# Kernel optimization log

Hardware: AMD Instinct MI355X
Metric: run time of the kernel (lower is better)

The kernel has to match this reference:

```python
"""Two layers of a hybrid causal decoder trunk with Hymba-style parallel head groups.

Each layer (x: (BATCH, SEQ, D_MODEL), conditioning c: (BATCH, D_MODEL)):
  1. macaron half-step SwiGLU FFN   x += 1/2 * gate1 * FFN1(adaLN1(RMSNorm(x)))
  2. parallel token mixing          x += gate2 * W_out [A | B | C](adaLN2(RMSNorm(x)) W_in)
       A: stick-breaking attention (4 heads x 64), no positional encoding, strictly causal
       B: LongNet dilated sliding-window attention (4 heads x 64), patterns (128,1),(512,4),(2048,16),
          QK-norm + rotary, patterns merged by their softmax denominators
       C: HGRN2 gated linear recurrence (4 heads, state 128 x 128), per-layer forget lower bound
  3. macaron half-step SwiGLU FFN   x += 1/2 * gate3 * FFN2(adaLN3(RMSNorm(x)))
adaLN: (shift, scale, gate) for the three sub-layers = SiLU(c) W_mod + b_mod.
Output: (BATCH, SEQ, D_MODEL).
"""
import jax, jax.numpy as jnp
from jax import lax

D_MODEL = 1024
BATCH = 2
SEQ = 16384
DEPTH = 2

HEAD_DIM = 64
SB_HEADS = 4
DIL_HEADS = 4
HGRN_HEADS = 4
HGRN_DK = 128
HGRN_DV = 128
SB_WIDTH = SB_HEADS * HEAD_DIM
DIL_WIDTH = DIL_HEADS * HEAD_DIM
HGRN_WIDTH = HGRN_HEADS * HGRN_DV
HGRN_KDIM = HGRN_HEADS * HGRN_DK
MIX_WIDTH = SB_WIDTH + DIL_WIDTH + HGRN_WIDTH
IN_SPLITS = (SB_WIDTH, SB_WIDTH, SB_WIDTH, DIL_WIDTH, DIL_WIDTH, DIL_WIDTH, HGRN_KDIM, HGRN_KDIM, HGRN_WIDTH, HGRN_WIDTH)
IN_WIDTH = 3 * SB_WIDTH + 3 * DIL_WIDTH + 2 * HGRN_KDIM + 2 * HGRN_WIDTH
D_FF = 2816
QBLK = 128
HGRN_CHUNK = 64
DIL_PATTERNS = ((128, 1), (512, 4), (2048, 16))
ROPE_THETA = 10000.0
EPS = 1e-6
LB_FLOOR = 1e-30
NEG_BIG = -1e30
N_MOD = 9
HALF_STEP = 0.5


def _rmsnorm(x):
    xf = x.astype(jnp.float32)
    return (xf * lax.rsqrt(jnp.mean(xf * xf, axis=-1, keepdims=True) + EPS)).astype(x.dtype)


def _split_heads(x, n_heads):
    b, s, w = x.shape
    return x.reshape(b, s, n_heads, w // n_heads).transpose(0, 2, 1, 3)


def _merge_heads(x):
    b, h, s, d = x.shape
    return x.transpose(0, 2, 1, 3).reshape(b, s, h * d)


def _rope(x):
    s, d = x.shape[2], x.shape[3]
    half = d // 2
    inv_freq = ROPE_THETA ** (-jnp.arange(half, dtype=jnp.float32) * 2.0 / d)
    ang = jnp.arange(s, dtype=jnp.float32)[:, None] * inv_freq[None, :]
    cos, sin = jnp.cos(ang), jnp.sin(ang)
    xf = x.astype(jnp.float32)
    x1, x2 = xf[..., :half], xf[..., half:]
    return jnp.concatenate([x1 * cos - x2 * sin, x2 * cos + x1 * sin], axis=-1).astype(x.dtype)


def _swiglu(h, w_gate, w_up, w_down):
    return (jax.nn.silu(h @ w_gate) * (h @ w_up)) @ w_down


def _stick_breaking(q, k, v):
    b, h, s, d = q.shape
    nb = s // QBLK
    qf = q.astype(jnp.float32) * (d ** -0.5)
    kf = k.astype(jnp.float32)
    vf = v.astype(jnp.float32)
    q_blocks = qf.reshape(b, h, nb, QBLK, d).transpose(2, 0, 1, 3, 4)
    starts = jnp.arange(nb, dtype=jnp.int32) * QBLK
    kpos = jnp.arange(s, dtype=jnp.int32)

    def block(args):
        qb, start = args
        z = jnp.einsum('bhqd,bhkd->bhqk', qb, kf)
        qpos = start + jnp.arange(QBLK, dtype=jnp.int32)
        causal = kpos[None, :] < qpos[:, None]
        log_not_beta = jnp.where(causal, jax.nn.log_sigmoid(-z), 0.0)
        tail = lax.cumsum(log_not_beta, axis=3, reverse=True) - log_not_beta
        log_w = jnp.where(causal, jax.nn.log_sigmoid(z) + tail, NEG_BIG)
        w = jnp.exp(log_w)
        return jnp.einsum('bhqk,bhkd->bhqd', w, vf)

    out = lax.map(block, (q_blocks, starts))
    return out.transpose(1, 2, 0, 3, 4).reshape(b, h, s, d)


def _dilated_partial(q, k, v, window, dilation):
    b, h, s, d = q.shape
    steps = window // dilation
    sub_len = -(-s // (QBLK * dilation)) * QBLK
    pad = sub_len * dilation - s
    nb = sub_len // QBLK

    def to_residue(x):
        x = jnp.pad(x.astype(jnp.float32), ((0, 0), (0, 0), (0, pad), (0, 0)))
        x = x.reshape(b, h, sub_len, dilation, d).transpose(0, 1, 3, 2, 4)
        return x.reshape(b, h, dilation, nb, QBLK, d)

    qr, kr, vr = to_residue(q), to_residue(k), to_residue(v)

    def with_prev_block(x):
        prev = jnp.pad(x, ((0, 0), (0, 0), (0, 0), (1, 0), (0, 0), (0, 0)))[:, :, :, :-1]
        return jnp.concatenate([prev, x], axis=4)

    kw, vw = with_prev_block(kr), with_prev_block(vr)
    scores = jnp.einsum('bhrnqd,bhrnkd->bhrnqk', qr, kw)
    a_idx = jnp.arange(QBLK)[:, None]
    k_idx = jnp.arange(2 * QBLK)[None, :]
    dist = a_idx + QBLK - k_idx
    band = (dist >= 0) & (dist <= steps)
    valid = band[None] & ((jnp.arange(nb)[:, None, None] > 0) | (k_idx[None] >= QBLK))
    scores = jnp.where(valid, scores, NEG_BIG)
    mx = jnp.max(scores, axis=-1)
    p = jnp.where(valid, jnp.exp(scores - mx[..., None]), 0.0)
    den = jnp.sum(p, axis=-1)
    num = jnp.einsum('bhrnqk,bhrnkd->bhrnqd', p, vw)

    def back(x):
        x = x.reshape((b, h, dilation, sub_len) + x.shape[5:])
        perm = (0, 1, 3, 2) + tuple(range(4, x.ndim))
        x = x.transpose(perm).reshape((b, h, sub_len * dilation) + x.shape[4:])
        return x[:, :, :s]

    return back(num), back(den), back(mx)


def _dilated_mixture(q, k, v):
    parts = [_dilated_partial(q, k, v, w, r) for (w, r) in DIL_PATTERNS]
    m_all = parts[0][2]
    for _, _, m in parts[1:]:
        m_all = jnp.maximum(m_all, m)
    num = 0.0
    den = 0.0
    for n_i, d_i, m_i in parts:
        scale = jnp.exp(m_i - m_all)
        num = num + n_i * scale[..., None]
        den = den + d_i * scale
    return num / den[..., None]


def _hgrn2_chunkwise(q, k, v, log_f):
    b, h, s, dk = q.shape
    dv = v.shape[-1]
    n = s // HGRN_CHUNK

    def chunks(x):
        return x.astype(jnp.float32).reshape(b, h, n, HGRN_CHUNK, x.shape[-1]).transpose(2, 0, 1, 3, 4)

    qc, kc, vc = chunks(q), chunks(k), chunks(v)
    g_cum = jnp.cumsum(chunks(log_f), axis=3)
    causal = jnp.tril(jnp.ones((HGRN_CHUNK, HGRN_CHUNK), dtype=bool))[:, :, None]

    def step(state, xs):
        qb, kb, vb, gb = xs
        diff = gb[:, :, :, None, :] - gb[:, :, None, :, :]
        decay = jnp.where(causal, jnp.exp(jnp.where(causal, diff, 0.0)), 0.0)
        scores = jnp.einsum('bhtd,bhsd,bhtsd->bhts', qb, kb, decay)
        o = jnp.einsum('bhts,bhsv->bhtv', scores, vb) + jnp.einsum('bhtd,bhdv->bhtv', qb * jnp.exp(gb), state)
        g_last = gb[:, :, -1, :]
        new_state = jnp.exp(g_last)[..., None] * state + jnp.einsum('bhsd,bhsv->bhdv', kb * jnp.exp(g_last[:, :, None, :] - gb), vb)
        return new_state, o

    state0 = jnp.zeros((b, h, dk, dv), jnp.float32)
    _, o = lax.scan(step, state0, (qc, kc, vc, g_cum))
    return o.transpose(1, 2, 0, 3, 4).reshape(b, h, s, dv)


def _hybrid_mixer(h, w_in, w_out, q_norm_g, k_norm_g, hgrn_norm_g, lower_bound):
    dt = h.dtype
    proj = h @ w_in
    offsets = []
    acc = 0
    for wdt in IN_SPLITS[:-1]:
        acc += wdt
        offsets.append(acc)
    qa, ka, va, qd, kd, vd, qh, fh, ih, gh = jnp.split(proj, offsets, axis=-1)

    o_a = _stick_breaking(_split_heads(qa, SB_HEADS), _split_heads(ka, SB_HEADS), _split_heads(va, SB_HEADS))

    qd = _rope(_rmsnorm(_split_heads(qd, DIL_HEADS)) * q_norm_g) * (HEAD_DIM ** -0.5)
    kd = _rope(_rmsnorm(_split_heads(kd, DIL_HEADS)) * k_norm_g)
    o_d = _dilated_mixture(qd, kd, _split_heads(vd, DIL_HEADS))

    lb = lower_bound.reshape(HGRN_HEADS, 1, HGRN_DK).astype(jnp.float32)
    z = _split_heads(fh, HGRN_HEADS).astype(jnp.float32)
    log_f = jnp.logaddexp(jnp.log(jnp.maximum(lb, LB_FLOOR)), jnp.log1p(-lb) + jax.nn.log_sigmoid(z))
    k_h = -jnp.expm1(log_f)
    q_h = jax.nn.silu(_split_heads(qh, HGRN_HEADS))
    o_h = _hgrn2_chunkwise(q_h, k_h, _split_heads(ih, HGRN_HEADS), log_f)
    o_h = _rmsnorm(o_h) * hgrn_norm_g * jax.nn.silu(_split_heads(gh, HGRN_HEADS).astype(jnp.float32))

    y = jnp.concatenate([_merge_heads(o_a).astype(dt), _merge_heads(o_d).astype(dt), _merge_heads(o_h).astype(dt)], axis=-1)
    return y @ w_out


def setup_inputs(seed: int = 0) -> dict:
    key = jax.random.key(seed)
    ks = jax.random.split(key, 16)

    def nrm(k, shape, scale):
        return jax.random.normal(k, shape, jnp.float32) * scale

    return {
        "x": nrm(ks[0], (BATCH, SEQ, D_MODEL), 1.0),
        "c": nrm(ks[1], (BATCH, D_MODEL), 1.0),
        "w_mod": nrm(ks[2], (DEPTH, D_MODEL, N_MOD * D_MODEL), D_MODEL ** -0.5),
        "b_mod": nrm(ks[3], (DEPTH, N_MOD * D_MODEL), 0.02),
        "ffn1_w_gate": nrm(ks[4], (DEPTH, D_MODEL, D_FF), D_MODEL ** -0.5),
        "ffn1_w_up": nrm(ks[5], (DEPTH, D_MODEL, D_FF), D_MODEL ** -0.5),
        "ffn1_w_down": nrm(ks[6], (DEPTH, D_FF, D_MODEL), D_FF ** -0.5),
        "w_in": nrm(ks[7], (DEPTH, D_MODEL, IN_WIDTH), D_MODEL ** -0.5),
        "w_out": nrm(ks[8], (DEPTH, MIX_WIDTH, D_MODEL), MIX_WIDTH ** -0.5),
        "q_norm_g": 1.0 + nrm(ks[9], (DEPTH, HEAD_DIM), 0.02),
        "k_norm_g": 1.0 + nrm(ks[10], (DEPTH, HEAD_DIM), 0.02),
        "hgrn_norm_g": 1.0 + nrm(ks[11], (DEPTH, HGRN_DV), 0.02),
        "hgrn_lb_logits": nrm(ks[12], (DEPTH, HGRN_KDIM), 0.5),
        "ffn2_w_gate": nrm(ks[13], (DEPTH, D_MODEL, D_FF), D_MODEL ** -0.5),
        "ffn2_w_up": nrm(ks[14], (DEPTH, D_MODEL, D_FF), D_MODEL ** -0.5),
        "ffn2_w_down": nrm(ks[15], (DEPTH, D_FF, D_MODEL), D_FF ** -0.5),
    }


def reference(x, c, w_mod, b_mod, ffn1_w_gate, ffn1_w_up, ffn1_w_down, w_in, w_out, q_norm_g, k_norm_g, hgrn_norm_g, hgrn_lb_logits, ffn2_w_gate, ffn2_w_up, ffn2_w_down):
    lb_sm = jax.nn.softmax(hgrn_lb_logits.astype(jnp.float32), axis=0)
    lower_bounds = jnp.clip(jnp.cumsum(lb_sm, axis=0) - lb_sm[0:1], 0.0, 1.0 - EPS)
    for l in range(DEPTH):
        mod = jax.nn.silu(c) @ w_mod[l] + b_mod[l]
        sh1, sc1, g1, sh2, sc2, g2, sh3, sc3, g3 = jnp.split(mod[:, None, :], N_MOD, axis=-1)
        h = _rmsnorm(x) * (1.0 + sc1) + sh1
        x = x + HALF_STEP * g1 * _swiglu(h, ffn1_w_gate[l], ffn1_w_up[l], ffn1_w_down[l])
        h = _rmsnorm(x) * (1.0 + sc2) + sh2
        x = x + g2 * _hybrid_mixer(h, w_in[l], w_out[l], q_norm_g[l], k_norm_g[l], hgrn_norm_g[l], lower_bounds[l])
        h = _rmsnorm(x) * (1.0 + sc3) + sh3
        x = x + HALF_STEP * g3 * _swiglu(h, ffn2_w_gate[l], ffn2_w_up[l], ffn2_w_down[l])
    return x
```

## Files before the change

kernel.hip:

```cpp
#include <hip/hip_runtime.h>
#include <hip/hip_cooperative_groups.h>
#include <cstdio>
#include <cstdint>
namespace cg = cooperative_groups;

typedef unsigned short bf16_t;
typedef short bf16x8 __attribute__((ext_vector_type(8)));
typedef _Float16 f16x8 __attribute__((ext_vector_type(8)));
typedef float f32x2 __attribute__((ext_vector_type(2)));
typedef float f32x4 __attribute__((ext_vector_type(4)));
typedef float f32x16 __attribute__((ext_vector_type(16)));
typedef unsigned u32x2 __attribute__((ext_vector_type(2)));
typedef unsigned u32x4 __attribute__((ext_vector_type(4)));
typedef __bf16 bf16x2_t __attribute__((ext_vector_type(2)));

#define DI __device__ __forceinline__
#define LAS __attribute__((address_space(3)))

constexpr int D_MODEL = 1024, BATCH = 2, SEQ = 16384, DEPTH = 2, D_FF = 2816;
constexpr int M_TOK = BATCH * SEQ;
constexpr int PW = 3584;
constexpr int C_QA = 0, C_KA = 256, C_VA = 512, C_QD = 768, C_KD = 1024, C_VD = 1280, C_QH = 1536, C_FH = 2048, C_IH = 2560, C_GH = 3072;
constexpr int NMOD = 9 * D_MODEL;
constexpr float EPS = 1e-6f;
constexpr float LOG2E = 1.4426950408889634f;
constexpr int NCHUNK = SEQ / 64;

constexpr size_t MiB = 1u << 20;
constexpr size_t W_GU = (size_t)2 * D_FF * D_MODEL * 2;
constexpr size_t W_DN = (size_t)D_MODEL * D_FF * 2;
constexpr size_t W_IN = (size_t)PW * D_MODEL * 2;
constexpr size_t W_OUT = (size_t)D_MODEL * D_MODEL * 2;
constexpr size_t WL_GU1 = 0, WL_DN1 = WL_GU1 + W_GU, WL_IN = WL_DN1 + W_DN, WL_OUT = WL_IN + W_IN, WL_GU2 = WL_OUT + W_OUT, WL_DN2 = WL_GU2 + W_GU, WL_SIZE = WL_DN2 + W_DN;
static_assert(WL_SIZE == 44040192, "weights per layer");
constexpr size_t WS_WEIGHTS = 0;
constexpr size_t WS_SMALL = 84 * MiB;
constexpr size_t WS_MOD = WS_SMALL, WS_LB = WS_SMALL + 256 * 1024;
constexpr size_t WS_DEC = 85 * MiB;
constexpr size_t WS_HB = 86 * MiB;
constexpr size_t WS_PNUM = WS_HB;
constexpr size_t WS_PDEN = WS_HB + 48 * MiB;
constexpr size_t WS_ACT = 150 * MiB;
constexpr size_t WS_Y = 374 * MiB;
constexpr size_t WS_ST = 438 * MiB;
constexpr size_t WS_END = 502 * MiB;

DI unsigned pk2(float lo, float hi) { f32x2 v = {lo, hi}; bf16x2_t b = __builtin_convertvector(v, bf16x2_t); return __builtin_bit_cast(unsigned, b); }
DI float bf2f(bf16_t b) { return __uint_as_float((unsigned)b << 16); }
DI float bflo(unsigned u) { return __uint_as_float(u << 16); }
DI float bfhi(unsigned u) { return __uint_as_float(u & 0xffff0000u); }
DI int crow(int reg, int h) { return (reg & 3) + 8 * (reg >> 2) + 4 * h; }
DI int krow(int s, int h, int j) { return 16 * s + 8 * (j >> 2) + 4 * h + (j & 3); }
DI float fexp2(float x) { return __builtin_amdgcn_exp2f(x); }
DI float flog2(float x) { return __builtin_amdgcn_logf(x); }
DI float frcp(float x) { return __builtin_amdgcn_rcpf(x); }
DI float silu_f(float g) { return g * frcp(1.0f + fexp2(-g * LOG2E)); }
#define MFMA_BF16(a, b, c) __builtin_amdgcn_mfma_f32_32x32x16_bf16((a), (b), (c), 0, 0, 0)
#define MFMA_F16(a, b, c) __builtin_amdgcn_mfma_f32_32x32x16_f16((a), (b), (c), 0, 0, 0)
#define LDS_WAIT() asm volatile("s_waitcnt lgkmcnt(0)" ::: "memory")

#ifdef SKIP_GEMM
#define GEMMCALL pg8::gemm_dummy
#else
#define GEMMCALL pg8::gemm_phase
#endif
namespace pg8 {
#define PG8_LAS __attribute__((address_space(3)))
constexpr int BM = 256, BK = 64, HALF = 128, HTB = HALF * BK * 2  , STAGE_BYTES = 8 * HTB, NXCD = 8, WGM = 8;

__host__ __device__ __forceinline__ int lds_byte(int r, int c) { const int st = (r >> 4) * 2 + (c >> 5), rr = r & 15, cc = c & 31, ob = rr * 64 + cc * 2; return st * 1024 + (ob ^ (((ob >> 9) & 1) << 5)); }
__host__ __device__ __forceinline__ void stage_rc(int b, int& R, int& C) { const int st = b / 1024, sb = b % 1024, swz = sb ^ (((sb >> 9) & 1) << 5); R = (st >> 1) * 16 + swz / 64; C = (st & 1) * 32 + (swz % 64) / 2; }
__host__ __device__ __forceinline__ int perm32(int rho) { const int n = rho >> 4, i = rho & 15; return 8 * (i >> 2) + 4 * n + (i & 3); }

struct Unit { int pm, pn; };
struct Gemm { const bf16_t* A; const bf16_t* Bt; int M, N, K; };

struct StaticOrder {
    int nM, nN, nwg, G, c;
    __host__ __device__ void init(int M, int N, int G_, int c_) { nM = M / BM; nN = N / BM; nwg = nM * nN; G = G_; c = c_; }
    __host__ __device__ bool next(int i, Unit& u) const {
        const long L = (long)i * G + c; if (L >= nwg) return false;
        int wgid = (int)L; { const int q = nwg / NXCD, r = nwg % NXCD, xcd = wgid % NXCD, off = wgid / NXCD; wgid = (xcd < r ? xcd * (q + 1) : r * (q + 1) + (xcd - r) * q) + off; }
        const int nig = WGM * nN, gid = wgid / nig, fm = gid * WGM, gsz = (nM - fm) < WGM ? (nM - fm) : WGM;
        u.pm = fm + ((wgid % nig) % gsz); u.pn = (wgid % nig) / gsz; return true;
    }
    __device__ __forceinline__ void a_ready(const Unit&) const {}
    __device__ __forceinline__ void done(const Unit&) const {}
};

struct EpiBf16 {
    static constexpr bool PERM = true, AFTER_DRAIN = false;
    bf16_t* O; int ldc;
    __device__ __forceinline__ void operator()(const f32x4 (&acc)[2][2][4][2], const Unit& u, int wr, int wc, int fr, int fq) const {
        const int row0 = u.pm * BM + wr * 64 + fr; const int col0 = u.pn * BM + wc * 32 + 8 * fq;
#pragma unroll
        for (int ai = 0; ai < 2; ++ai)
#pragma unroll
            for (int m = 0; m < 4; ++m) { bf16_t* rowp = O + (size_t)(row0 + ai * HALF + m * 16) * ldc + col0;
#pragma unroll
                for (int bj = 0; bj < 2; ++bj) { const f32x4 v0 = acc[ai][bj][m][0], v1 = acc[ai][bj][m][1];
                    u32x4 w; w.x = pk2(v0[0], v0[1]); w.y = pk2(v0[2], v0[3]); w.z = pk2(v1[0], v1[1]); w.w = pk2(v1[2], v1[3]);
                    *(u32x4*)(rowp + bj * HALF) = w; } }
    }
};
struct EpiSwiGLU {
    static constexpr bool PERM = true, AFTER_DRAIN = false;
    bf16_t* O; int ldc;
    __device__ __forceinline__ void operator()(const f32x4 (&acc)[2][2][4][2], const Unit& u, int wr, int wc, int fr, int fq) const {
        const int row0 = u.pm * BM + wr * 64 + fr; const int col0 = u.pn * HALF + wc * 32 + 8 * fq;
#pragma unroll
        for (int ai = 0; ai < 2; ++ai)
#pragma unroll
            for (int m = 0; m < 4; ++m) { bf16_t* rowp = O + (size_t)(row0 + ai * HALF + m * 16) * ldc + col0;
                const f32x4 g0 = acc[ai][0][m][0], g1 = acc[ai][0][m][1], u0 = acc[ai][1][m][0], u1 = acc[ai][1][m][1];
                float r[8];
#pragma unroll
                for (int e = 0; e < 4; ++e) { r[e] = silu_f(g0[e]) * u0[e]; r[4 + e] = silu_f(g1[e]) * u1[e]; }
                u32x4 w; w.x = pk2(r[0], r[1]); w.y = pk2(r[2], r[3]); w.z = pk2(r[4], r[5]); w.w = pk2(r[6], r[7]);
                *(u32x4*)rowp = w; }
    }
// ... 63 lines not shown
    S.a_ready(cur);
    if constexpr (SP2) {
        PG8_STAGE(PG8_SB(0, 0), cB, voffB); PG8_STAGE(PG8_SB(0, 1), cB + hstep, voffB); PG8_STAGE(PG8_SA(0, 0), cA, voffA); PG8_STAGE(PG8_SA(0, 1), cA + hstep, voffA);
        if (wr == 1) PG8_BAR;
        PG8_WAIT_V(2); PG8_BAR;
        PG8_STAGE(PG8_SB(1, 0), cB + kstep, voffB); PG8_STAGE(PG8_SA(1, 0), cA + kstep, voffA); PG8_STAGE(PG8_SB(1, 1), cB + hstep + kstep, voffB);
        PG8_WAIT_V(6); PG8_BAR;
    } else {
        PG8_STAGE(PG8_SB(0, 0), cB, voffB); PG8_STAGE(PG8_SA(0, 0), cA, voffA); PG8_STAGE(PG8_SB(0, 1), cB + hstep, voffB); PG8_STAGE(PG8_SA(0, 1), cA + hstep, voffA);
        if (wr == 1) PG8_BAR;
        PG8_WAIT_V(4); PG8_BAR;
        PG8_STAGE(PG8_SB(1, 0), cB + kstep, voffB); PG8_STAGE(PG8_SA(1, 0), cA + kstep, voffA); PG8_STAGE(PG8_SB(1, 1), cB + hstep + kstep, voffB);
        PG8_WAIT_V(6); PG8_BAR;
    }
    for (;;) {
        const bool has_next = S.next(ui + 1, nxt);
        const char* nA = has_next ? (const char*)g.A + (size_t)nxt.pm * tstep : cA; const char* nB = has_next ? (const char*)g.Bt + (size_t)nxt.pn * tstep : cB;
        for (int t = 0; t < nt; t += 2) {
            const bool last = (t == nt - 2);
            const char* a1 = cA + (size_t)(t + 1) * kstep;
            const char* a2 = last ? nA : cA + (size_t)(t + 2) * kstep; const char* b2 = last ? nB : cB + (size_t)(t + 2) * kstep;
            const char* a3 = a2 + kstep; const char* b3 = b2 + kstep;
            if (last && has_next) S.a_ready(nxt);
            if constexpr (SP2) {
            PG8_LDB(B0, 0, 0); PG8_LDB(B1, 0, 1); PG8_SCHED; PG8_LDA(At, 0, 0); PG8_STAGE(PG8_SA(1, 1), a1 + hstep, voffA);
            PG8_WAIT_V(8); PG8_WAIT_L(0); PG8_BAR; PG8_MMA(0, 0, At, B0); PG8_MMA(0, 1, At, B1); PG8_BAR; PG8_SCHED;
            PG8_LDA(At, 0, 1); PG8_STAGE(PG8_SB(0, 0), b2, voffB); PG8_STAGE(PG8_SB(0, 1), b2 + hstep, voffB); PG8_STAGE(PG8_SA(0, 0), a2, voffA);
            PG8_WAIT_V(8); PG8_WAIT_L(0); PG8_BAR; PG8_MMA(1, 0, At, B0); PG8_MMA(1, 1, At, B1); PG8_BAR; PG8_SCHED;
            PG8_LDB(B0, 1, 0); PG8_LDB(B1, 1, 1); PG8_SCHED; PG8_LDA(At, 1, 0); PG8_STAGE(PG8_SA(0, 1), a2 + hstep, voffA);
            PG8_WAIT_V(8); PG8_WAIT_L(0); PG8_BAR; PG8_MMA(0, 0, At, B0); PG8_MMA(0, 1, At, B1); PG8_BAR; PG8_SCHED;
            PG8_LDA(At, 1, 1); PG8_STAGE(PG8_SB(1, 0), b3, voffB); PG8_STAGE(PG8_SB(1, 1), b3 + hstep, voffB); PG8_STAGE(PG8_SA(1, 0), a3, voffA);
            PG8_WAIT_V(8); PG8_WAIT_L(0); PG8_BAR; PG8_MMA(1, 0, At, B0); PG8_MMA(1, 1, At, B1); PG8_BAR; PG8_SCHED;
            } else {
            PG8_LDB(B0, 0, 0); PG8_SCHED; PG8_LDA(At, 0, 0); PG8_STAGE(PG8_SA(1, 1), a1 + hstep, voffA);
            PG8_WAIT_L(8); PG8_BAR; PG8_WAIT_L(0); PG8_MMA(0, 0, At, B0); PG8_BAR; PG8_SCHED;
            PG8_LDB(B1, 0, 1); PG8_STAGE(PG8_SB(0, 0), b2, voffB);
            PG8_BAR; PG8_WAIT_L(0); PG8_MMA(0, 1, At, B1); PG8_BAR;
            PG8_LDA(At, 0, 1); PG8_STAGE(PG8_SA(0, 0), a2, voffA);
            PG8_BAR; PG8_WAIT_L(0); PG8_MMA(1, 0, At, B0); PG8_BAR; PG8_SCHED;
            PG8_STAGE(PG8_SB(0, 1), b2 + hstep, voffB);
            PG8_WAIT_V(6); PG8_BAR; PG8_MMA(1, 1, At, B1); PG8_BAR;
            PG8_LDB(B0, 1, 0); PG8_SCHED; PG8_LDA(At, 1, 0); PG8_STAGE(PG8_SA(0, 1), a2 + hstep, voffA);
            PG8_WAIT_L(8); PG8_BAR; PG8_WAIT_L(0); PG8_MMA(0, 0, At, B0); PG8_BAR; PG8_SCHED;
            PG8_LDB(B1, 1, 1); PG8_STAGE(PG8_SB(1, 0), b3, voffB);
            PG8_BAR; PG8_WAIT_L(0); PG8_MMA(0, 1, At, B1); PG8_BAR;
            PG8_LDA(At, 1, 1); PG8_STAGE(PG8_SA(1, 0), a3, voffA);
            PG8_BAR; PG8_WAIT_L(0); PG8_MMA(1, 0, At, B0); PG8_BAR; PG8_SCHED;
            PG8_STAGE(PG8_SB(1, 1), b3 + hstep, voffB);
            PG8_WAIT_V(6); PG8_BAR; PG8_MMA(1, 1, At, B1); PG8_BAR;
            }
        }
        if constexpr (ALIGN_EPI) { if (wr == 0) PG8_BAR; }
        if constexpr (!Epi::AFTER_DRAIN) { E(acc, cur, wr, wc, fr, fq); S.done(cur); }
        if (!has_next) break;
#pragma unroll
        for (int a = 0; a < 2; ++a)
#pragma unroll
            for (int b = 0; b < 2; ++b)
#pragma unroll
                for (int m = 0; m < 4; ++m)
#pragma unroll
                    for (int n = 0; n < 2; ++n) acc[a][b][m][n] = (f32x4){0.f, 0.f, 0.f, 0.f};
        cur = nxt; cA = nA; cB = nB; ++ui;
        if constexpr (ALIGN_EPI) { if (wr == 1) PG8_BAR; }
    }
    PG8_WAIT_V(0);
    if constexpr (!ALIGN_EPI) { if (wr == 0) PG8_BAR; }
    PG8_BAR;
#undef PG8_SA
#undef PG8_SB
#undef PG8_STAGE
#undef PG8_LDA
#undef PG8_LDB
#undef PG8_MMA
#undef PG8_WAIT_V
#undef PG8_WAIT_L
#undef PG8_BAR
#undef PG8_SCHED
}
template <class Epi, class Sched, bool A=false, bool B=false> __device__ __forceinline__ void gemm_dummy(PG8_LAS unsigned char* lds, const Gemm g, const Sched& S, const Epi& E) {}
}

constexpr bool G_ALIGN = true, G_SP2 = true;
constexpr int LDS_BYTES = 147456;

struct Params {
    const float* x; const float* c; const float* w_mod; const float* b_mod;
    const float* f1g; const float* f1u; const float* f1d; const float* w_in; const float* w_out;
    const float* qng; const float* kng; const float* hng; const float* lbl;
    const float* f2g; const float* f2u; const float* f2d;
    float* out; unsigned char* ws;
};

template <class T> DI T* lau(T* p) { asm volatile("" : "+s"(p)); return p; }
DI float shx(float v, int o, int lane) { return __int_as_float(__builtin_amdgcn_ds_bpermute((lane ^ o) << 2, __float_as_int(v))); }
DI float wave_sum(float v, int lane) {
#pragma unroll
    for (int o = 1; o < 64; o <<= 1) v += shx(v, o, lane);
    return v;
}

DI void transpose_item(const float* W, int K, int N, bf16_t* WT, int mode, float* scr, int item, int lane) {
    const int nblk = N / 32, kb = item / nblk, nb = item % nblk, k0 = 64 * kb, n0 = 32 * nb;
    const int drow0 = (mode == 0) ? n0 : ((n0 >> 7) * 256 + (n0 & 127) + (mode == 2 ? 128 : 0));
#pragma unroll 8
    for (int i = 0; i < 32; ++i) { const int kk = 2 * i + (lane >> 5); scr[kk * 33 + (lane & 31)] = W[(size_t)(k0 + kk) * N + n0 + (lane & 31)]; }
    LDS_WAIT(); asm volatile("" ::: "memory");
    const int cch = lane & 7;
#pragma unroll
    for (int j = 0; j < 4; ++j) { const int n = (lane >> 3) + 8 * j; const float* s = scr + (8 * cch) * 33 + n;
        u32x4 o; o.x = pk2(s[0 * 33], s[1 * 33]); o.y = pk2(s[2 * 33], s[3 * 33]); o.z = pk2(s[4 * 33], s[5 * 33]); o.w = pk2(s[6 * 33], s[7 * 33]);
        *(u32x4*)(WT + (size_t)(drow0 + n) * K + k0 + 8 * cch) = o; }
    LDS_WAIT(); asm volatile("" ::: "memory");
}

DI void phase_prep(const Params& p, unsigned char* lds, int gw, int NGW, int wave, int lane) {
    float* scr = (float*)(lds + wave * 16384);
    constexpr int I_G = (D_MODEL / 64) * (D_FF / 32);
    constexpr int I_D = (D_FF / 64) * (D_MODEL / 32);
    constexpr int I_IN = (D_MODEL / 64) * (PW / 32);
    constexpr int I_OUT = (D_MODEL / 64) * (D_MODEL / 32);
    constexpr int I_LAYER = 4 * I_G + 2 * I_D + I_IN + I_OUT;
    constexpr int I_MOD = DEPTH * (NMOD / 64);
    constexpr int NITEMS = I_MOD + 1 + DEPTH * I_LAYER;
    for (int it = gw; it < NITEMS; it += NGW) {
        if (it < I_MOD) {
            const int l = it / (NMOD / 64), n = (it % (NMOD / 64)) * 64 + lane;
            for (int k = lane; k < 2 * D_MODEL; k += 64) scr[k] = silu_f(p.c[k]);
            LDS_WAIT(); asm volatile("" ::: "memory");
            const float* W = p.w_mod + (size_t)l * D_MODEL * NMOD + n;
            float a0 = 0.f, a1 = 0.f;
#pragma unroll 8
            for (int k = 0; k < D_MODEL; ++k) { const float w = W[(size_t)k * NMOD]; a0 += scr[k] * w; a1 += scr[D_MODEL + k] * w; }
            const float bm = p.b_mod[l * NMOD + n];
            float* mod = (float*)(p.ws + WS_MOD);
            mod[(l * 2 + 0) * NMOD + n] = a0 + bm; mod[(l * 2 + 1) * NMOD + n] = a1 + bm;
            LDS_WAIT(); asm volatile("" ::: "memory");
            continue;
        }
        if (it == I_MOD) {
            float* lb = (float*)(p.ws + WS_LB);
            for (int i = lane; i < 512; i += 64) { const float l0 = p.lbl[i], l1 = p.lbl[512 + i]; const float mx = fmaxf(l0, l1);
                const float e0 = __expf(l0 - mx), e1 = __expf(l1 - mx); const float s0 = e0 / (e0 + e1), s1 = e1 / (e0 + e1);
                lb[i] = fminf(fmaxf(s0 - s0, 0.f), 1.0f - EPS); lb[512 + i] = fminf(fmaxf((s0 + s1) - s0, 0.f), 1.0f - EPS); }
            continue;
        }
        int r = it - I_MOD - 1; const int l = r / I_LAYER; r -= l * I_LAYER;
        bf16_t* wl = (bf16_t*)(p.ws + WS_WEIGHTS + (size_t)l * WL_SIZE);
        const size_t o_gu = (size_t)l * D_MODEL * D_FF, o_in = (size_t)l * D_MODEL * PW, o_out = (size_t)l * D_MODEL * D_MODEL;
        if (r < I_G) { transpose_item(p.f1g + o_gu, D_MODEL, D_FF, wl + WL_GU1 / 2, 1, scr, r, lane); continue; } r -= I_G;
        if (r < I_G) { transpose_item(p.f1u + o_gu, D_MODEL, D_FF, wl + WL_GU1 / 2, 2, scr, r, lane); continue; } r -= I_G;
        if (r < I_D) { transpose_item(p.f1d + o_gu, D_FF, D_MODEL, wl + WL_DN1 / 2, 0, scr, r, lane); continue; } r -= I_D;
        if (r < I_IN) { transpose_item(p.w_in + o_in, D_MODEL, PW, wl + WL_IN / 2, 0, scr, r, lane); continue; } r -= I_IN;
        if (r < I_OUT) { transpose_item(p.w_out + o_out, D_MODEL, D_MODEL, wl + WL_OUT / 2, 0, scr, r, lane); continue; } r -= I_OUT;
        if (r < I_G) { transpose_item(p.f2g + o_gu, D_MODEL, D_FF, wl + WL_GU2 / 2, 1, scr, r, lane); continue; } r -= I_G;
        if (r < I_G) { transpose_item(p.f2u + o_gu, D_MODEL, D_FF, wl + WL_GU2 / 2, 2, scr, r, lane); continue; } r -= I_G;
        transpose_item(p.f2d + o_gu, D_FF, D_MODEL, wl + WL_DN2 / 2, 0, scr, r, lane);
    }
}

DI void phase_norm(const float* X, const float* sh, const float* sc, bf16_t* HB, int gw, int NGW, int lane) {
    for (int m = gw; m < M_TOK; m += NGW) {
        const int b = m / SEQ;
        const f32x4* xr = (const f32x4*)(X + (size_t)m * D_MODEL) + lane;
        f32x4 v[4]; float s = 0.f;
#pragma unroll
        for (int j = 0; j < 4; ++j) { v[j] = xr[64 * j]; s += (v[j].x * v[j].x + v[j].y * v[j].y) + (v[j].z * v[j].z + v[j].w * v[j].w); }
        const float r = 1.0f / sqrtf(wave_sum(s, lane) * (1.0f / D_MODEL) + EPS);
        u32x2* o8 = (u32x2*)(HB + (size_t)m * D_MODEL) + lane;
#pragma unroll
        for (int j = 0; j < 4; ++j) {
            const f32x4 scv = *((const f32x4*)(sc + (size_t)b * NMOD) + lane + 64 * j), shv = *((const f32x4*)(sh + (size_t)b * NMOD) + lane + 64 * j);
            const f32x4 h = v[j] * r * (scv + 1.0f) + shv;
            u32x2 w; w.x = pk2(h.x, h.y); w.y = pk2(h.z, h.w); o8[64 * j] = w; }
    }
}

DI void sb_unit(const bf16_t* proj, bf16_t* Y, int b, int hd, int qt, int lane) {
    const int q = lane & 31, hh = lane >> 5;
    const size_t rowbase = (size_t)b * SEQ;
    const bf16_t* qp = proj + (rowbase + qt * 32 + q) * PW + C_QA + hd * 64 + 8 * hh;
    bf16x8 qf[4];
// ... 287 lines not shown
    const int vt = wave >> 1, ti = wave & 1, l31 = lane & 31, hh = lane >> 5;
    f32x16 acc;
#pragma unroll
    for (int i = 0; i < 16; ++i) acc[i] = 0.f;
    {
        const bf16_t* sp = ST + ((size_t)bh * NCHUNK + n) * 16384 + (32 * vt + l31) * 128 + 8 * hh;
#pragma unroll
        for (int ks = 0; ks < 8; ++ks) {
            const bf16x8 af = *(const bf16x8*)(sp + 16 * ks);
            const bf16x8 bfr = *(const bf16x8*)(lds + H_QB + ((32 * ti + l31) * 136 + 16 * ks + 8 * hh) * 2);
            acc = MFMA_BF16(af, bfr, acc);
        }
    }
    for (int si = 0; si <= ti; ++si) {
        f32x16 Sc;
#pragma unroll
        for (int i = 0; i < 16; ++i) Sc[i] = 0.f;
#pragma unroll
        for (int ks = 0; ks < 8; ++ks) {
            const bf16x8 af = *(const bf16x8*)(lds + H_KT + ((32 * si + l31) * 136 + 16 * ks + 8 * hh) * 2);
            const bf16x8 bfr = *(const bf16x8*)(lds + H_QA + ((32 * ti + l31) * 136 + 16 * ks + 8 * hh) * 2);
            Sc = MFMA_BF16(af, bfr, Sc);
        }
        unsigned pw[8];
#pragma unroll
        for (int i = 0; i < 16; i += 2) {
            const bool v0 = (si < ti) || (crow(i, hh) <= l31), v1 = (si < ti) || (crow(i + 1, hh) <= l31);
            pw[i >> 1] = pk2(v0 ? Sc[i] : 0.f, v1 ? Sc[i + 1] : 0.f);
        }
        bf16x8 pf[2];
        pf[0] = __builtin_bit_cast(bf16x8, (u32x4){pw[0], pw[1], pw[2], pw[3]});
        pf[1] = __builtin_bit_cast(bf16x8, (u32x4){pw[4], pw[5], pw[6], pw[7]});
#pragma unroll
        for (int ks = 0; ks < 2; ++ks) {
            const unsigned char* vb = lds + H_VT + ((32 * vt + l31) * 72 + 32 * si + 16 * ks + 4 * hh) * 2;
            const u32x2 lo = *(const u32x2*)vb, hi = *(const u32x2*)(vb + 16);
            const bf16x8 af = __builtin_bit_cast(bf16x8, (u32x4){lo.x, lo.y, hi.x, hi.y});
            acc = MFMA_BF16(af, pf[ks], acc);
        }
    }
    float ss = 0.f;
#pragma unroll
    for (int i = 0; i < 16; ++i) ss += acc[i] * acc[i];
    ss += shx(ss, 32, lane);
    float* RED = (float*)(lds + H_RED);
    if (hh == 0) RED[vt * 64 + 32 * ti + l31] = ss;
    __syncthreads();
    const int t = 32 * ti + l31;
    const float tot = RED[t] + RED[64 + t] + RED[128 + t] + RED[192 + t];
    const float rs = 1.0f / sqrtf(tot * (1.0f / 128.0f) + EPS);
    const bf16_t* gp = proj + (R0 + t) * PW + C_GH + hd * 128 + 32 * vt + 4 * hh;
    bf16_t* yp = Y + (R0 + t) * D_MODEL + 512 + hd * 128 + 32 * vt + 4 * hh;
    const float* gn = hng + 32 * vt + 4 * hh;
#pragma unroll
    for (int g = 0; g < 4; ++g) {
        const u32x2 gv = *(const u32x2*)(gp + 8 * g);
        const f32x4 nn = *(const f32x4*)(gn + 8 * g);
        const float r0 = acc[4 * g] * rs * nn.x * silu_f(bflo(gv.x)), r1 = acc[4 * g + 1] * rs * nn.y * silu_f(bfhi(gv.x));
        const float r2 = acc[4 * g + 2] * rs * nn.z * silu_f(bflo(gv.y)), r3 = acc[4 * g + 3] * rs * nn.w * silu_f(bfhi(gv.y));
        u32x2 w; w.x = pk2(r0, r1); w.y = pk2(r2, r3);
        *(u32x2*)(yp + 8 * g) = w;
    }
    __syncthreads();
}

#define CTX() \
    const Params* kp_ = (const Params*)__builtin_amdgcn_kernarg_segment_ptr(); asm volatile("" : "+s"(kp_)); const Params& p = *kp_; \
    int tid_ = threadIdx.x; asm volatile("" : "+v"(tid_)); const int tid = tid_, lane = tid & 63, wave = __builtin_amdgcn_readfirstlane(tid >> 6); \
    const int G = gridDim.x, bid = blockIdx.x; const int gw = wave * G + bid, NGW = G * 8; unsigned char* ws = p.ws; \
    (void)lane; (void)gw; (void)NGW; (void)ws; (void)tid;
#define WLP(l) ((const bf16_t*)(ws + WS_WEIGHTS + (size_t)(l) * WL_SIZE))
#define MLP(l) ((const float*)(ws + WS_MOD) + (size_t)(l) * 2 * NMOD)

template <class Epi> DI void run_gemm(PG8_LAS unsigned char* glds, const bf16_t* A, const bf16_t* Bt, int N, int K, const Epi& E) {
    int G_ = gridDim.x, b_ = blockIdx.x; asm volatile("" : "+s"(G_), "+s"(b_));
    pg8::Gemm g{A, Bt, M_TOK, N, K}; pg8::StaticOrder S; S.init(M_TOK, N, G_, b_);
    GEMMCALL<Epi, pg8::StaticOrder, G_ALIGN, G_SP2>(glds, g, S, E);
}

__global__ void __launch_bounds__(512) fwd_kernel(Params p_unused) {
    extern __shared__ __attribute__((aligned(16))) unsigned char lds[];
    cg::grid_group grid = cg::this_grid();
    PG8_LAS unsigned char* glds = (PG8_LAS unsigned char*)lds;
#ifndef SKIP_PREP
    { CTX(); phase_prep(p, lds, gw, NGW, wave, lane); }
#endif
    grid.sync();

#pragma unroll 1
    for (int l = 0; l < DEPTH; ++l) {
        { CTX(); const float* ml = MLP(l); phase_norm((l == 0) ? p.x : p.out, ml + 0 * D_MODEL, ml + 1 * D_MODEL, (bf16_t*)(ws + WS_HB), gw, NGW, lane); }
        grid.sync();
        { CTX(); run_gemm(glds, (const bf16_t*)(ws + WS_HB), WLP(l) + WL_GU1 / 2, 2 * D_FF, D_MODEL, pg8::EpiSwiGLU{(bf16_t*)(ws + WS_ACT), D_FF}); }
        grid.sync();
        { CTX(); run_gemm(glds, (const bf16_t*)(ws + WS_ACT), WLP(l) + WL_DN1 / 2, D_MODEL, D_FF, pg8::EpiRes{(l == 0) ? p.x : p.out, p.out, MLP(l) + 2 * D_MODEL, NMOD, 0.5f}); }
        grid.sync();
        { CTX(); const float* ml = MLP(l); phase_norm(p.out, ml + 3 * D_MODEL, ml + 4 * D_MODEL, (bf16_t*)(ws + WS_HB), gw, NGW, lane); }
        grid.sync();
        { CTX(); run_gemm(glds, (const bf16_t*)(ws + WS_HB), WLP(l) + WL_IN / 2, PW, D_MODEL, pg8::EpiBf16{(bf16_t*)(ws + WS_ACT), PW}); }
        grid.sync();
#ifndef SKIP_H1
        { CTX(); for (int u = bid; u < 8 * NCHUNK; u += G) hgrn_h1_unit(lds, (const bf16_t*)(ws + WS_ACT), (const float*)(ws + WS_LB) + l * 512, (bf16_t*)(ws + WS_ST), (float*)(ws + WS_DEC), u, tid, wave, lane); }
#endif
#ifndef SKIP_QK
        { CTX(); for (int m = gw; m < M_TOK; m += NGW) qkprep_token((bf16_t*)(ws + WS_ACT), p.qng + l * 64, p.kng + l * 64, m, lane); }
#endif
#ifndef SKIP_SB
        { CTX(); for (int u = gw; u < 8 * (SEQ / 32); u += NGW) { const int bh = u / (SEQ / 32), qt = (SEQ / 32 - 1) - u % (SEQ / 32); sb_unit((const bf16_t*)(ws + WS_ACT), (bf16_t*)(ws + WS_Y), bh >> 2, bh & 3, qt, lane); } }
#endif
        grid.sync();
#ifndef SKIP_SCAN
        { CTX(); hgrn_scan((bf16_t*)(ws + WS_ST), (const float*)(ws + WS_DEC), bid * 512 + tid); }
#endif
#ifndef SKIP_DIL
        { CTX();
            float gq = fabsf(p.qng[l * 64 + lane]), gk = fabsf(p.kng[l * 64 + lane]);
#pragma unroll
            for (int o = 1; o < 64; o <<= 1) { gq = fmaxf(gq, shx(gq, o, lane)); gk = fmaxf(gk, shx(gk, o, lane)); }
            const float m2 = 8.0f * gq * gk * LOG2E;
            for (int u = gw; u < 3 * 8 * 512; u += NGW) {
                const int pat = u / 4096, rem = u % 4096, bh = rem / 512, tile = rem % 512;
                const int tpr = 512 >> (2 * pat);
                dil_unit((const bf16_t*)(ws + WS_ACT), (bf16_t*)(ws + WS_PNUM), (float*)(ws + WS_PDEN), bh >> 2, bh & 3, pat, tile / tpr, tile % tpr, m2, lane);
            }
        }
#endif
        grid.sync();
#ifndef SKIP_H3
        { CTX(); for (int u = bid; u < 8 * NCHUNK; u += G) hgrn_h3_unit(lds, (const bf16_t*)(ws + WS_ACT), (const float*)(ws + WS_LB) + l * 512, (const bf16_t*)(ws + WS_ST), p.hng + l * 128, (bf16_t*)(ws + WS_Y), u, tid, wave, lane); }
#endif
        { CTX(); for (int m = gw; m < M_TOK; m += NGW) dil_merge_row((const bf16_t*)(ws + WS_PNUM), (const float*)(ws + WS_PDEN), (bf16_t*)(ws + WS_Y), m, lane); }
        grid.sync();
        { CTX(); run_gemm(glds, (const bf16_t*)(ws + WS_Y), WLP(l) + WL_OUT / 2, D_MODEL, D_MODEL, pg8::EpiRes{p.out, p.out, MLP(l) + 5 * D_MODEL, NMOD, 1.0f}); }
        grid.sync();
        { CTX(); const float* ml = MLP(l); phase_norm(p.out, ml + 6 * D_MODEL, ml + 7 * D_MODEL, (bf16_t*)(ws + WS_HB), gw, NGW, lane); }
        grid.sync();
        { CTX(); run_gemm(glds, (const bf16_t*)(ws + WS_HB), WLP(l) + WL_GU2 / 2, 2 * D_FF, D_MODEL, pg8::EpiSwiGLU{(bf16_t*)(ws + WS_ACT), D_FF}); }
        grid.sync();
        { CTX(); run_gemm(glds, (const bf16_t*)(ws + WS_ACT), WLP(l) + WL_DN2 / 2, D_MODEL, D_FF, pg8::EpiRes{p.out, p.out, MLP(l) + 8 * D_MODEL, NMOD, 0.5f}); }
        grid.sync();
    }
}

extern "C" void kernel_launch(void* const* d_in, const int* in_sizes, int n_in, void* d_out, int out_size, void* d_ws, size_t ws_size, hipStream_t stream) {
    static int grid = 0;
    if (grid == 0) {
        if (n_in != 16 || ws_size < WS_END) { fprintf(stderr, "kernel_launch: unexpected n_in %d / ws %zu\n", n_in, ws_size); grid = -1; return; }
        int dev = 0, cus = 0, per_cu = 0;
        hipGetDevice(&dev);
        hipDeviceGetAttribute(&cus, hipDeviceAttributeMultiprocessorCount, dev);
        if (hipFuncSetAttribute((const void*)fwd_kernel, hipFuncAttributeMaxDynamicSharedMemorySize, LDS_BYTES) != hipSuccess) { fprintf(stderr, "kernel_launch: hipFuncSetAttribute failed\n"); grid = -1; return; }
        if (hipOccupancyMaxActiveBlocksPerMultiprocessor(&per_cu, (const void*)fwd_kernel, 512, LDS_BYTES) != hipSuccess || per_cu < 1) { fprintf(stderr, "kernel_launch: occupancy query gave %d\n", per_cu); per_cu = 1; }
        (void)hipGetLastError();
        grid = cus * per_cu;
    }
    if (grid < 0) return;
    Params p{};
    p.x = (const float*)d_in[0]; p.c = (const float*)d_in[1]; p.w_mod = (const float*)d_in[2]; p.b_mod = (const float*)d_in[3];
    p.f1g = (const float*)d_in[4]; p.f1u = (const float*)d_in[5]; p.f1d = (const float*)d_in[6]; p.w_in = (const float*)d_in[7]; p.w_out = (const float*)d_in[8];
    p.qng = (const float*)d_in[9]; p.kng = (const float*)d_in[10]; p.hng = (const float*)d_in[11]; p.lbl = (const float*)d_in[12];
    p.f2g = (const float*)d_in[13]; p.f2u = (const float*)d_in[14]; p.f2d = (const float*)d_in[15];
    p.out = (float*)d_out; p.ws = (unsigned char*)d_ws;
    void* args[] = {&p};
    hipError_t e = hipLaunchCooperativeKernel((const void*)fwd_kernel, dim3(grid), dim3(512), args, LDS_BYTES, stream);
    if (e != hipSuccess) fprintf(stderr, "cooperative launch failed: %s (grid %d)\n", hipGetErrorString(e), grid);
}
```

Baseline: 4.987 ms.

## Replace cooperative grid.sync with hierarchical per-XCD atomic grid barrier

Swaps the cooperative-groups grid.sync calls inside the layer loop for a custom two-level barrier. Blocks first arrive on a counter for their XCD, and the last arriver on each XCD then arrives on a global top-level counter. This is meant to cut barrier latency and cross-die atomic traffic across the roughly 26 grid-wide syncs per forward pass. It adds complexity: per-XCD block counts are learned at runtime, generation counters live in workspace, and spin loops have timeout escapes that could silently break ordering if they ever trigger.

```diff
diff --git a/kernel.hip b/kernel.hip
--- a/kernel.hip
+++ b/kernel.hip
@@ -35,7 +35,7 @@
 static_assert(WL_SIZE == 44040192, "weights per layer");
 constexpr size_t WS_WEIGHTS = 0;
 constexpr size_t WS_SMALL = 84 * MiB;
-constexpr size_t WS_MOD = WS_SMALL, WS_LB = WS_SMALL + 256 * 1024;
+constexpr size_t WS_MOD = WS_SMALL, WS_LB = WS_SMALL + 256 * 1024, WS_BAR = WS_SMALL + 512 * 1024;
 constexpr size_t WS_DEC = 85 * MiB;
 constexpr size_t WS_HB = 86 * MiB;
 constexpr size_t WS_PNUM = WS_HB;
@@ -265,7 +265,7 @@
 }
 
 constexpr bool G_ALIGN = true, G_SP2 = true;
-constexpr int LDS_BYTES = 147456;
+constexpr int LDS_BYTES = 147456, LDS_MISC = 131072 + 64;
 
 struct Params {
     const float* x; const float* c; const float* w_mod; const float* b_mod;
@@ -281,6 +281,63 @@
 #pragma unroll
     for (int o = 1; o < 64; o <<= 1) v += shx(v, o, lane);
     return v;
+}
+
+
+#define XB_TMO      128
+#define XB_XCNT(j)  (256  + 64 * (j))
+#define XB_XSUB(j)  (1280 + 64 * (j))
+#define XB_XGEN(j)  (2304 + 64 * (j))
+#define XB_TOP      3328
+#define XB_TOPGEN   3392
+#define XCD_BAR_WORDS 3456
+#define XB_SPIN_CAP (1u << 21)
+DI unsigned xb_ld(unsigned* p)              { return __hip_atomic_load(p, __ATOMIC_RELAXED, __HIP_MEMORY_SCOPE_AGENT); }
+DI unsigned xb_add(unsigned* p, unsigned v) { return __hip_atomic_fetch_add(p, v, __ATOMIC_RELAXED, __HIP_MEMORY_SCOPE_AGENT); }
+DI unsigned xb_xcc_id() { return (unsigned)__builtin_amdgcn_s_getreg((3 << 11) | 20) & 0xFu; }
+#define XB_SPIN(cond, bar) do { unsigned _sp = 0; while (cond) { __builtin_amdgcn_s_sleep(1); \
+    if ((++_sp & 255u) == 0u) { if (xb_ld(&(bar)[XB_TMO])) break; if (_sp > XB_SPIN_CAP) { atomicAdd(&(bar)[XB_TMO], 1u); break; } } } } while (0)
+struct XcdBarrier { unsigned* bar; unsigned x; volatile LAS unsigned* st; };
+DI void xcd_barrier_complete(unsigned* bar, unsigned x, unsigned& nloc, unsigned& nx) {
+    const unsigned G = gridDim.x * gridDim.y * gridDim.z;
+    unsigned sum, cnt, mine, sp = 0u;
+    for (;;) {
+        sum = 0u; cnt = 0u; mine = 0u;
+#pragma unroll
+        for (unsigned j = 0; j < 16; ++j) { const unsigned c = xb_ld(&bar[XB_XCNT(j)]); sum += c; cnt += (c > 0u) ? 1u : 0u; mine = (j == x) ? c : mine; }
+        if (sum == G) break;
+        __builtin_amdgcn_s_sleep(1);
+        if ((++sp & 255u) == 0u) { if (xb_ld(&bar[XB_TMO])) break; if (sp > XB_SPIN_CAP) { atomicAdd(&bar[XB_TMO], 1u); break; } }
+    }
+    nloc = mine > 0u ? mine : 1u; nx = cnt > 0u ? cnt : 1u;
+}
+DI void xcd_barrier(const XcdBarrier& b) {
+    asm volatile("s_waitcnt vmcnt(0)" ::: "memory");
+    __syncthreads();
+    if (threadIdx.x == 0) {
+        unsigned* bar = b.bar;
+        __builtin_amdgcn_s_waitcnt(0);
+        unsigned nloc = b.st[0], nx = b.st[1];
+        if (nloc == 0u) { xcd_barrier_complete(bar, b.x, nloc, nx); b.st[0] = nloc; b.st[1] = nx; }
+        const unsigned old = xb_add(&bar[XB_XSUB(b.x)], 1u);
+        const unsigned gen = old / nloc;
+        if (old + 1u == (gen + 1u) * nloc) {
+            __builtin_amdgcn_fence(__ATOMIC_RELEASE, "agent");
+            asm volatile("s_waitcnt vmcnt(0)" ::: "memory");
+            const unsigned og = xb_add(&bar[XB_TOP], 1u);
+            const unsigned tg = og / nx;
+            if (og + 1u == (tg + 1u) * nx) xb_add(&bar[XB_TOPGEN], 1u);
+            else XB_SPIN(xb_ld(&bar[XB_TOPGEN]) == tg, bar);
+            __builtin_amdgcn_fence(__ATOMIC_ACQUIRE, "agent");
+            xb_add(&bar[XB_XGEN(b.x)], 1u);
+            asm volatile("s_waitcnt vmcnt(0)" ::: "memory");
+        } else {
+            XB_SPIN(xb_ld(&bar[XB_XGEN(b.x)]) == gen, bar);
+            __builtin_amdgcn_fence(__ATOMIC_ACQUIRE, "agent");
+            asm volatile("s_waitcnt vmcnt(0)" ::: "memory");
+        }
+    }
+    __syncthreads();
 }
 
 DI void transpose_item(const float* W, int K, int N, bf16_t* WT, int mode, float* scr, int item, int lane) {
@@ -734,23 +791,27 @@
     extern __shared__ __attribute__((aligned(16))) unsigned char lds[];
     cg::grid_group grid = cg::this_grid();
     PG8_LAS unsigned char* glds = (PG8_LAS unsigned char*)lds;
+    { CTX(); if (tid < 2) ((volatile LAS unsigned*)(glds + LDS_MISC))[tid] = 0u;
+      if (bid == 0) { unsigned* bw = (unsigned*)(ws + WS_BAR); for (int i = tid; i < XCD_BAR_WORDS; i += 512) bw[i] = 0u; } }
 #ifndef SKIP_PREP
     { CTX(); phase_prep(p, lds, gw, NGW, wave, lane); }
 #endif
     grid.sync();
+    { CTX(); if (tid == 0) (void)xb_add((unsigned*)(ws + WS_BAR) + XB_XCNT(xb_xcc_id()), 1u); }
+#define GRID_BAR() do { CTX(); XcdBarrier xb_; xb_.bar = (unsigned*)(ws + WS_BAR); xb_.x = xb_xcc_id(); xb_.st = (volatile LAS unsigned*)(glds + LDS_MISC); xcd_barrier(xb_); } while (0)
 
 #pragma unroll 1
     for (int l = 0; l < DEPTH; ++l) {
         { CTX(); const float* ml = MLP(l); phase_norm((l == 0) ? p.x : p.out, ml + 0 * D_MODEL, ml + 1 * D_MODEL, (bf16_t*)(ws + WS_HB), gw, NGW, lane); }
-        grid.sync();
+        GRID_BAR();
         { CTX(); run_gemm(glds, (const bf16_t*)(ws + WS_HB), WLP(l) + WL_GU1 / 2, 2 * D_FF, D_MODEL, pg8::EpiSwiGLU{(bf16_t*)(ws + WS_ACT), D_FF}); }
-        grid.sync();
+        GRID_BAR();
         { CTX(); run_gemm(glds, (const bf16_t*)(ws + WS_ACT), WLP(l) + WL_DN1 / 2, D_MODEL, D_FF, pg8::EpiRes{(l == 0) ? p.x : p.out, p.out, MLP(l) + 2 * D_MODEL, NMOD, 0.5f}); }
-        grid.sync();
+        GRID_BAR();
         { CTX(); const float* ml = MLP(l); phase_norm(p.out, ml + 3 * D_MODEL, ml + 4 * D_MODEL, (bf16_t*)(ws + WS_HB), gw, NGW, lane); }
-        grid.sync();
+        GRID_BAR();
         { CTX(); run_gemm(glds, (const bf16_t*)(ws + WS_HB), WLP(l) + WL_IN / 2, PW, D_MODEL, pg8::EpiBf16{(bf16_t*)(ws + WS_ACT), PW}); }
-        grid.sync();
+        GRID_BAR();
 #ifndef SKIP_H1
         { CTX(); for (int u = bid; u < 8 * NCHUNK; u += G) hgrn_h1_unit(lds, (const bf16_t*)(ws + WS_ACT), (const float*)(ws + WS_LB) + l * 512, (bf16_t*)(ws + WS_ST), (float*)(ws + WS_DEC), u, tid, wave, lane); }
 #endif
@@ -760,7 +821,7 @@
 #ifndef SKIP_SB
         { CTX(); for (int u = gw; u < 8 * (SEQ / 32); u += NGW) { const int bh = u / (SEQ / 32), qt = (SEQ / 32 - 1) - u % (SEQ / 32); sb_unit((const bf16_t*)(ws + WS_ACT), (bf16_t*)(ws + WS_Y), bh >> 2, bh & 3, qt, lane); } }
 #endif
-        grid.sync();
+        GRID_BAR();
 #ifndef SKIP_SCAN
         { CTX(); hgrn_scan((bf16_t*)(ws + WS_ST), (const float*)(ws + WS_DEC), bid * 512 + tid); }
 #endif
@@ -777,20 +838,20 @@
             }
         }
 #endif
-        grid.sync();
+        GRID_BAR();
 #ifndef SKIP_H3
         { CTX(); for (int u = bid; u < 8 * NCHUNK; u += G) hgrn_h3_unit(lds, (const bf16_t*)(ws + WS_ACT), (const float*)(ws + WS_LB) + l * 512, (const bf16_t*)(ws + WS_ST), p.hng + l * 128, (bf16_t*)(ws + WS_Y), u, tid, wave, lane); }
 #endif
         { CTX(); for (int m = gw; m < M_TOK; m += NGW) dil_merge_row((const bf16_t*)(ws + WS_PNUM), (const float*)(ws + WS_PDEN), (bf16_t*)(ws + WS_Y), m, lane); }
-        grid.sync();
+        GRID_BAR();
         { CTX(); run_gemm(glds, (const bf16_t*)(ws + WS_Y), WLP(l) + WL_OUT / 2, D_MODEL, D_MODEL, pg8::EpiRes{p.out, p.out, MLP(l) + 5 * D_MODEL, NMOD, 1.0f}); }
-        grid.sync();
+        GRID_BAR();
         { CTX(); const float* ml = MLP(l); phase_norm(p.out, ml + 6 * D_MODEL, ml + 7 * D_MODEL, (bf16_t*)(ws + WS_HB), gw, NGW, lane); }
-        grid.sync();
+        GRID_BAR();
         { CTX(); run_gemm(glds, (const bf16_t*)(ws + WS_HB), WLP(l) + WL_GU2 / 2, 2 * D_FF, D_MODEL, pg8::EpiSwiGLU{(bf16_t*)(ws + WS_ACT), D_FF}); }
-        grid.sync();
+        GRID_BAR();
         { CTX(); run_gemm(glds, (const bf16_t*)(ws + WS_ACT), WLP(l) + WL_DN2 / 2, D_MODEL, D_FF, pg8::EpiRes{p.out, p.out, MLP(l) + 8 * D_MODEL, NMOD, 0.5f}); }
-        grid.sync();
+        GRID_BAR();
     }
 }
 
```

Result: faster. 4.524 ms (-9.3%).
